# Kernel optimization log

Measured on AMD Instinct MI355X. Metric: run time of the kernel, lower is better.

The kernel has to match this reference:

```python
"""Hybrid YOCO-style decoder trunk: DEPTH//2 chunked causal gMLP (spatial-gating) layers, then DEPTH-DEPTH//2 multi-head latent attention layers that all read one shared K/V.

Shared K/V: the compressed latent, the rotary key, and the per-head keys and values are computed once from the residual stream after the last gMLP layer.
Conditioning: every sub-layer (and the shared K/V path) is modulated by an adaLN shift/scale, and each residual add uses an adaLN gate from c.

Inputs:  x (BATCH, SEQ, D_MODEL) float32, c (BATCH, D_MODEL) float32, plus the weights.
Output:  (BATCH, SEQ, D_MODEL).
"""
import jax, jax.numpy as jnp
from jax import lax

D_MODEL = 2048
BATCH = 4
SEQ = 8192
DEPTH = 4

N_A_LAYERS = DEPTH // 2
N_B_LAYERS = DEPTH - N_A_LAYERS
GM_WIDTH = 2 * D_MODEL
GM_GROUPS = 16
GM_GROUP_DIM = GM_WIDTH // GM_GROUPS
CHUNK = 128
N_HEADS = 16
QK_NOPE_DIM = 128
QK_ROPE_DIM = 64
V_HEAD_DIM = 128
Q_LORA_RANK = 512
KV_LORA_RANK = 512
ATTN_WIDTH = N_HEADS * V_HEAD_DIM
ROPE_THETA = 10000.0
Q_BLOCK = 128
EPS = 1e-6


def rms_norm(x, g):
    xf = x.astype(jnp.float32)
    y = xf * lax.rsqrt(jnp.mean(xf * xf, axis=-1, keepdims=True) + EPS)
    return (y * g.astype(jnp.float32)).astype(x.dtype)


def layer_norm(x, g, b):
    xf = x.astype(jnp.float32)
    mu = jnp.mean(xf, axis=-1, keepdims=True)
    xc = xf - mu
    y = xc * lax.rsqrt(jnp.mean(xc * xc, axis=-1, keepdims=True) + EPS)
    return (y * g.astype(jnp.float32) + b.astype(jnp.float32)).astype(x.dtype)


def ada_mod(c, w, b):
    return (jax.nn.silu(c) @ w + b)[:, None, :]


def rope_tables(seq_len):
    pos = jnp.arange(seq_len, dtype=jnp.float32)
    inv_freq = ROPE_THETA ** (-jnp.arange(0, QK_ROPE_DIM, 2, dtype=jnp.float32) / QK_ROPE_DIM)
    ang = pos[:, None] * inv_freq[None, :]
    return jnp.cos(ang), jnp.sin(ang)


def apply_rope(x, cos, sin):
    xf = x.astype(jnp.float32)
    x1, x2 = jnp.split(xf, 2, axis=-1)
    return jnp.concatenate([x1 * cos - x2 * sin, x2 * cos + x1 * sin], axis=-1).astype(x.dtype)


def gmlp_mixer(h, w_in, ln_g, ln_b, w_s, b_s, w_out):
    B, S, _ = h.shape
    u, v, z = jnp.split(h @ w_in, 3, axis=-1)
    u = jax.nn.gelu(u)
    v = layer_norm(jax.nn.gelu(v), ln_g, ln_b)
    causal = jnp.tril(jnp.ones((CHUNK, CHUNK), dtype=bool))
    ws = jnp.where(causal, w_s, 0.0).astype(v.dtype)
    vc = v.reshape(B, S // CHUNK, CHUNK, GM_GROUPS, GM_GROUP_DIM)
    mixed = jnp.einsum('gts,bnsgc->bntgc', ws, vc) + b_s.T[None, None, :, :, None].astype(v.dtype)
    y = u * mixed.reshape(B, S, GM_WIDTH) * jax.nn.silu(z)
    return y @ w_out


def mla_shared_kv(h, w_dkv, g_kva, w_ukv, g_kn, g_kr, cos, sin):
    B, S, _ = h.shape
    c_kv, k_r = jnp.split(h @ w_dkv, [KV_LORA_RANK], axis=-1)
    c_kv = rms_norm(c_kv, g_kva)
    kv = (c_kv @ w_ukv).reshape(B, S, N_HEADS, QK_NOPE_DIM + V_HEAD_DIM)
    k_nope, v = jnp.split(kv, [QK_NOPE_DIM], axis=-1)
    k_nope = rms_norm(k_nope, g_kn)
    k_rope = apply_rope(rms_norm(k_r, g_kr), cos, sin)
    return k_nope, k_rope, v


def causal_block_attention(q_nope, q_rope, k_nope, k_rope, v):
    B, S, H, _ = q_nope.shape
    nb = S // Q_BLOCK
    scale = (QK_NOPE_DIM + QK_ROPE_DIM) ** -0.5
    qn = q_nope.reshape(B, nb, Q_BLOCK, H, QK_NOPE_DIM).transpose(1, 0, 2, 3, 4)
    qr = q_rope.reshape(B, nb, Q_BLOCK, H, QK_ROPE_DIM).transpose(1, 0, 2, 3, 4)
    k_pos = jnp.arange(S)

    def block(args):
        qn_b, qr_b, i = args
        s = (jnp.einsum('bqhd,bkhd->bhqk', qn_b, k_nope)
             + jnp.einsum('bqhr,bkr->bhqk', qr_b, k_rope)).astype(jnp.float32) * scale
        q_pos = i * Q_BLOCK + jnp.arange(Q_BLOCK)
        s = jnp.where(k_pos[None, :] <= q_pos[:, None], s, -jnp.inf)
        p = jax.nn.softmax(s, axis=-1).astype(v.dtype)
        return jnp.einsum('bhqk,bkhd->bqhd', p, v)

    o = lax.map(block, (qn, qr, jnp.arange(nb)))
    return o.transpose(1, 0, 2, 3, 4).reshape(B, S, H, V_HEAD_DIM)


def mla_mixer(h, k_nope, k_rope, v, w_in, g_qa, w_uq, g_qn, g_qr, w_out, cos, sin):
    B, S, _ = h.shape
    c_q, z = jnp.split(h @ w_in, [Q_LORA_RANK], axis=-1)
    q = (rms_norm(c_q, g_qa) @ w_uq).reshape(B, S, N_HEADS, QK_NOPE_DIM + QK_ROPE_DIM)
    q_nope, q_rope = jnp.split(q, [QK_NOPE_DIM], axis=-1)
    q_nope = rms_norm(q_nope, g_qn)
    q_rope = apply_rope(rms_norm(q_rope, g_qr), cos[:, None, :], sin[:, None, :])
    o = causal_block_attention(q_nope, q_rope, k_nope, k_rope, v)
    y = o.reshape(B, S, ATTN_WIDTH) * jax.nn.silu(z)
    return y @ w_out


def setup_inputs(seed: int = 0) -> dict:
    key = jax.random.key(seed)
    ks = iter(jax.random.split(key, 32))
    D = D_MODEL

    def nrm(shape, std):
        return std * jax.random.normal(next(ks), shape, jnp.float32)

    return {
        "x": nrm((BATCH, SEQ, D), 1.0),
        "c": nrm((BATCH, D), 1.0),
        "ada_w": nrm((DEPTH, D, 3 * D), 0.5 * D ** -0.5),
        "ada_b": nrm((DEPTH, 3 * D), 0.02),
        "norm_g": 1.0 + nrm((DEPTH, D), 0.02),
        "a_w_in": nrm((N_A_LAYERS, D, 3 * GM_WIDTH), D ** -0.5),
        "a_ln_g": 1.0 + nrm((N_A_LAYERS, GM_WIDTH), 0.02),
        "a_ln_b": nrm((N_A_LAYERS, GM_WIDTH), 0.02),
        "a_w_s": nrm((N_A_LAYERS, GM_GROUPS, CHUNK, CHUNK), CHUNK ** -0.5),
        "a_b_s": 1.0 + nrm((N_A_LAYERS, GM_GROUPS, CHUNK), 0.1),
        "a_w_out": nrm((N_A_LAYERS, GM_WIDTH, D), GM_WIDTH ** -0.5),
        "kv_ada_w": nrm((D, 2 * D), 0.5 * D ** -0.5),
        "kv_ada_b": nrm((2 * D,), 0.02),
        "kv_norm_g": 1.0 + nrm((D,), 0.02),
        "kv_w_dkv": nrm((D, KV_LORA_RANK + QK_ROPE_DIM), D ** -0.5),
        "kv_g_kva": 1.0 + nrm((KV_LORA_RANK,), 0.02),
        "kv_w_ukv": nrm((KV_LORA_RANK, N_HEADS * (QK_NOPE_DIM + V_HEAD_DIM)), KV_LORA_RANK ** -0.5),
        "kv_g_kn": 1.0 + nrm((QK_NOPE_DIM,), 0.02),
        "kv_g_kr": 1.0 + nrm((QK_ROPE_DIM,), 0.02),
        "b_w_in": nrm((N_B_LAYERS, D, Q_LORA_RANK + ATTN_WIDTH), D ** -0.5),
        "b_g_qa": 1.0 + nrm((N_B_LAYERS, Q_LORA_RANK), 0.02),
        "b_w_uq": nrm((N_B_LAYERS, Q_LORA_RANK, N_HEADS * (QK_NOPE_DIM + QK_ROPE_DIM)), Q_LORA_RANK ** -0.5),
        "b_g_qn": 1.0 + nrm((N_B_LAYERS, QK_NOPE_DIM), 0.02),
        "b_g_qr": 1.0 + nrm((N_B_LAYERS, QK_ROPE_DIM), 0.02),
        "b_w_out": nrm((N_B_LAYERS, ATTN_WIDTH, D), ATTN_WIDTH ** -0.5),
    }


def reference(x, c, ada_w, ada_b, norm_g, a_w_in, a_ln_g, a_ln_b, a_w_s, a_b_s, a_w_out,
              kv_ada_w, kv_ada_b, kv_norm_g, kv_w_dkv, kv_g_kva, kv_w_ukv, kv_g_kn, kv_g_kr,
              b_w_in, b_g_qa, b_w_uq, b_g_qn, b_g_qr, b_w_out):
    cos, sin = rope_tables(x.shape[1])
    k_nope = k_rope = v = None
    for i in range(DEPTH):
        if i == N_A_LAYERS:
            kv_shift, kv_scale = jnp.split(ada_mod(c, kv_ada_w, kv_ada_b), 2, axis=-1)
            h_kv = rms_norm(x, kv_norm_g) * (1.0 + kv_scale) + kv_shift
            k_nope, k_rope, v = mla_shared_kv(h_kv, kv_w_dkv, kv_g_kva, kv_w_ukv, kv_g_kn, kv_g_kr, cos, sin)
        shift, scale, gate = jnp.split(ada_mod(c, ada_w[i], ada_b[i]), 3, axis=-1)
        h = rms_norm(x, norm_g[i]) * (1.0 + scale) + shift
        if i < N_A_LAYERS:
            out = gmlp_mixer(h, a_w_in[i], a_ln_g[i], a_ln_b[i], a_w_s[i], a_b_s[i], a_w_out[i])
        else:
            j = i - N_A_LAYERS
            out = mla_mixer(h, k_nope, k_rope, v, b_w_in[j], b_g_qa[j], b_w_uq[j], b_g_qn[j],
                            b_g_qr[j], b_w_out[j], cos, sin)
        x = x + gate * out
    return x
```

## Files before the change

### kernel.hip

```cpp
#include <hip/hip_runtime.h>
#include <hip/hip_cooperative_groups.h>
#include <cstdio>
#include <cstdint>
namespace cg = cooperative_groups;

#ifndef PHSEL
#define PHSEL 0xFFFF
#endif
#ifndef REP_ATTN
#define REP_ATTN 1
#endif
#ifndef REP_AIN
#define REP_AIN 1
#endif
#ifndef REP_GEMM
#define REP_GEMM 1
#endif
#ifndef REP_LIGHT
#define REP_LIGHT 1
#endif
#ifndef MK_SINGLE
#define MK_SINGLE 1
#endif

typedef unsigned short bf16_t;
typedef short bf16x8 __attribute__((ext_vector_type(8)));
typedef float f32x2 __attribute__((ext_vector_type(2)));
typedef float f32x4 __attribute__((ext_vector_type(4)));
typedef float f32x16 __attribute__((ext_vector_type(16)));
typedef unsigned u32x4 __attribute__((ext_vector_type(4)));
typedef unsigned u32x2 __attribute__((ext_vector_type(2)));
#define LAS __attribute__((address_space(3)))
#define GAS __attribute__((address_space(1)))
// ... 66 lines not shown
    __syncthreads();
    if (TID == 0) {
        const unsigned G = gridDim.x, g = (unsigned)BID & 7u;
        const unsigned cnt = (G + 7u - g) >> 3;
        const unsigned ngrp = G < 8u ? G : 8u;
        __builtin_amdgcn_fence(__ATOMIC_RELEASE, "agent");
        const unsigned old = __hip_atomic_fetch_add(bar + 64 * (1 + g), 1u, __ATOMIC_RELAXED, __HIP_MEMORY_SCOPE_AGENT);
        if (old + 1u == cnt * epoch) {
            __builtin_amdgcn_fence(__ATOMIC_ACQ_REL, "agent");
            __hip_atomic_fetch_add(bar, 1u, __ATOMIC_RELAXED, __HIP_MEMORY_SCOPE_AGENT);
        }
        while (__hip_atomic_load(bar, __ATOMIC_RELAXED, __HIP_MEMORY_SCOPE_AGENT) < ngrp * epoch) __builtin_amdgcn_s_sleep(1);
        __builtin_amdgcn_fence(__ATOMIC_ACQUIRE, "agent");
    }
    __syncthreads();
}

namespace pg8 {
constexpr int BM = 256, BK = 64, HALF = 128, HTB = HALF * BK * 2, STAGE_BYTES = 8 * HTB, NXCD = 8, WGM = 8;
__host__ __device__ __forceinline__ int lds_byte(int r, int c) { const int st = (r >> 4) * 2 + (c >> 5), rr = r & 15, cc = c & 31, ob = rr * 64 + cc * 2; return st * 1024 + (ob ^ (((ob >> 9) & 1) << 5)); }
__host__ __device__ __forceinline__ void stage_rc(int b, int& R, int& C) { const int st = b / 1024, sb = b % 1024, swz = sb ^ (((sb >> 9) & 1) << 5); R = (st >> 1) * 16 + swz / 64; C = (st & 1) * 32 + (swz % 64) / 2; }
__host__ __device__ __forceinline__ int perm32(int rho) { const int n = rho >> 4, i = rho & 15; return 8 * (i >> 2) + 4 * n + (i & 3); }
struct Unit { int pm, pn; };
struct Gemm { const bf16_t* A; const bf16_t* Bt; int M, N, K; };
struct StaticOrder {
    int nM, nN, nwg, G, c;
    __host__ __device__ void init(int M, int N, int G_, int c_) { nM = M / BM; nN = N / BM; nwg = nM * nN; G = G_; c = c_; }
    __host__ __device__ bool next(int i, Unit& u) const {
        const long L = (long)i * G + c; if (L >= nwg) return false;
        int wgid = (int)L; { const int q = nwg / NXCD, r = nwg % NXCD, xcd = wgid % NXCD, off = wgid / NXCD; wgid = (xcd < r ? xcd * (q + 1) : r * (q + 1) + (xcd - r) * q) + off; }
        const int nig = WGM * nN, gid = wgid / nig, fm = gid * WGM, gsz = (nM - fm) < WGM ? (nM - fm) : WGM;
        u.pm = fm + ((wgid % nig) % gsz); u.pn = (wgid % nig) / gsz; return true;
    }
    __device__ __forceinline__ void a_ready(const Unit&) const {}
    __device__ __forceinline__ void done(const Unit&) const {}
};

template <class Epi, class Sched>
__device__ __forceinline__ void gemm_phase(const int TID, LAS unsigned char* lds, const Gemm g, const Sched& S, const Epi& E) {
    const int tid = TID, wid = __builtin_amdgcn_readfirstlane(tid >> 6), lane = tid & 63, wr = wid >> 2, wc = wid & 3, fr = lane & 15, fq = lane >> 4;
    const int K = g.K, nt = K / BK;
    unsigned voffA[2], voffB[2];
#pragma unroll
    for (int i = 0; i < 2; ++i) { int R, C; stage_rc(tid * 16 + i * 8192, R, C); const int Rb = Epi::PERM ? ((R & ~31) + perm32(R & 31)) : R;
        voffA[i] = (unsigned)(R * K + C) * 2u; voffB[i] = (unsigned)(Rb * K + C) * 2u; }
    const size_t kstep = (size_t)(BK * 2);
    const size_t hstep = (size_t)HALF * K * 2;
    const size_t tstep = 2 * hstep;
    const unsigned ldsw = (unsigned)wid * 1024u;
    const int aoff = lds_byte(wr * 64 + fr, fq * 8), boff = lds_byte(wc * 32 + fr, fq * 8);
#define PG8_SA(b, h) (((b) * 2 + (h)) * HTB)
#define PG8_SB(b, h) ((4 + (b) * 2 + (h)) * HTB)
#define PG8_STAGE(bufoff, gbase, voff) do { _Pragma("unroll") for (int _i = 0; _i < 2; ++_i) \
        __builtin_amdgcn_global_load_lds((const unsigned*)((const char*)(gbase) + (voff)[_i]), (LAS unsigned*)(lds + (bufoff) + ldsw + _i * 8192), 16, 0, 0); } while (0)
#define PG8_LDA(dst, b, h) do { _Pragma("unroll") for (int m = 0; m < 4; ++m) _Pragma("unroll") for (int k = 0; k < 2; ++k) dst[m][k] = *(const LAS bf16x8*)(lds + PG8_SA(b, h) + aoff + m * 2048 + k * 1024); } while (0)
#define PG8_LDB(dst, b, h) do { _Pragma("unroll") for (int n = 0; n < 2; ++n) _Pragma("unroll") for (int k = 0; k < 2; ++k) dst[n][k] = *(const LAS bf16x8*)(lds + PG8_SB(b, h) + boff + n * 2048 + k * 1024); } while (0)
#define PG8_MMA(ai, bj, At, Bt) do { __builtin_amdgcn_s_setprio(1); _Pragma("unroll") for (int m = 0; m < 4; ++m) _Pragma("unroll") for (int n = 0; n < 2; ++n) _Pragma("unroll") for (int k = 0; k < 2; ++k) \
        acc[ai][bj][m][n] = __builtin_amdgcn_mfma_f32_16x16x32_bf16(Bt[n][k], At[m][k], acc[ai][bj][m][n], 0, 0, 0); __builtin_amdgcn_s_setprio(0); } while (0)
#define PG8_WAIT_V(n) asm volatile("s_waitcnt vmcnt(" #n ")" ::: "memory")
#define PG8_WAIT_L(n) asm volatile("s_waitcnt lgkmcnt(" #n ")" ::: "memory")
#define PG8_BAR __builtin_amdgcn_s_barrier()
#define PG8_SCHED __builtin_amdgcn_sched_barrier(0)
    Unit cur, nxt; int ui = 0;
    if (!S.next(0, cur)) return;
    f32x4 acc[2][2][4][2];
#pragma unroll
    for (int a = 0; a < 2; ++a)
#pragma unroll
        for (int b = 0; b < 2; ++b)
#pragma unroll
            for (int m = 0; m < 4; ++m)
#pragma unroll
                for (int n = 0; n < 2; ++n) acc[a][b][m][n] = (f32x4){0.f, 0.f, 0.f, 0.f};
    bf16x8 At[4][2], B0[2][2], B1[2][2];
    const char* cA = (const char*)g.A + (size_t)cur.pm * tstep; const char* cB = (const char*)g.Bt + (size_t)cur.pn * tstep;
    S.a_ready(cur);
    PG8_STAGE(PG8_SB(0, 0), cB, voffB); PG8_STAGE(PG8_SA(0, 0), cA, voffA); PG8_STAGE(PG8_SB(0, 1), cB + hstep, voffB); PG8_STAGE(PG8_SA(0, 1), cA + hstep, voffA);
    if (wr == 1) PG8_BAR;
    PG8_WAIT_V(4); PG8_BAR;
    PG8_STAGE(PG8_SB(1, 0), cB + kstep, voffB); PG8_STAGE(PG8_SA(1, 0), cA + kstep, voffA); PG8_STAGE(PG8_SB(1, 1), cB + hstep + kstep, voffB);
    PG8_WAIT_V(6); PG8_BAR;
    for (;;) {
        const bool has_next = S.next(ui + 1, nxt);
        const char* nA = has_next ? (const char*)g.A + (size_t)nxt.pm * tstep : cA; const char* nB = has_next ? (const char*)g.Bt + (size_t)nxt.pn * tstep : cB;
        for (int t = 0; t < nt; t += 2) {
            const bool last = (t == nt - 2);
            const char* a1 = cA + (size_t)(t + 1) * kstep;
            const char* a2 = last ? nA : cA + (size_t)(t + 2) * kstep; const char* b2 = last ? nB : cB + (size_t)(t + 2) * kstep;
            const char* a3 = a2 + kstep; const char* b3 = b2 + kstep;
            if (last && has_next) S.a_ready(nxt);
            PG8_LDB(B0, 0, 0); PG8_SCHED; PG8_LDA(At, 0, 0); PG8_STAGE(PG8_SA(1, 1), a1 + hstep, voffA);
            PG8_WAIT_L(8); PG8_BAR; PG8_WAIT_L(0); PG8_MMA(0, 0, At, B0); PG8_BAR; PG8_SCHED;
            PG8_LDB(B1, 0, 1); PG8_STAGE(PG8_SB(0, 0), b2, voffB);
            PG8_BAR; PG8_WAIT_L(0); PG8_MMA(0, 1, At, B1); PG8_BAR;
            PG8_LDA(At, 0, 1); PG8_STAGE(PG8_SA(0, 0), a2, voffA);
            PG8_BAR; PG8_WAIT_L(0); PG8_MMA(1, 0, At, B0); PG8_BAR; PG8_SCHED;
            PG8_STAGE(PG8_SB(0, 1), b2 + hstep, voffB);
            PG8_WAIT_V(6); PG8_BAR; PG8_MMA(1, 1, At, B1); PG8_BAR;
            PG8_LDB(B0, 1, 0); PG8_SCHED; PG8_LDA(At, 1, 0); PG8_STAGE(PG8_SA(0, 1), a2 + hstep, voffA);
            PG8_WAIT_L(8); PG8_BAR; PG8_WAIT_L(0); PG8_MMA(0, 0, At, B0); PG8_BAR; PG8_SCHED;
            PG8_LDB(B1, 1, 1); PG8_STAGE(PG8_SB(1, 0), b3, voffB);
            PG8_BAR; PG8_WAIT_L(0); PG8_MMA(0, 1, At, B1); PG8_BAR;
            PG8_LDA(At, 1, 1); PG8_STAGE(PG8_SA(1, 0), a3, voffA);
            PG8_BAR; PG8_WAIT_L(0); PG8_MMA(1, 0, At, B0); PG8_BAR; PG8_SCHED;
            PG8_STAGE(PG8_SB(1, 1), b3 + hstep, voffB);
            PG8_WAIT_V(6); PG8_BAR; PG8_MMA(1, 1, At, B1); PG8_BAR;
        }
        E(acc, cur, wr, wc, fr, fq);
        if (!has_next) break;
#pragma unroll
        for (int a = 0; a < 2; ++a)
#pragma unroll
            for (int b = 0; b < 2; ++b)
#pragma unroll
                for (int m = 0; m < 4; ++m)
#pragma unroll
                    for (int n = 0; n < 2; ++n) acc[a][b][m][n] = (f32x4){0.f, 0.f, 0.f, 0.f};
        cur = nxt; cA = nA; cB = nB; ++ui;
    }
    PG8_WAIT_V(0);
    if (wr == 0) PG8_BAR;
    PG8_BAR;
// ... 13 lines not shown

struct EpiUZ {
    static constexpr bool PERM = true;
    bf16_t* P;
    __device__ __forceinline__ void operator()(const f32x4 (&acc)[2][2][4][2], const Unit& u, int wr, int wc, int fr_, int fq_) const {
        int fr = fr_, fq = fq_; asm volatile("" : "+v"(fr), "+v"(fq));
        const int row0 = u.pm * 256 + wr * 64 + fr;
        const int col = u.pn * 128 + wc * 32 + 8 * fq;
#pragma unroll
        for (int ai = 0; ai < 2; ++ai)
#pragma unroll
            for (int m = 0; m < 4; ++m) {
                const size_t row = (size_t)(row0 + ai * 128 + m * 16);
                float r[8];
#pragma unroll
                for (int n = 0; n < 2; ++n)
#pragma unroll
                    for (int i = 0; i < 4; ++i) {
                        const float uu = acc[ai][0][m][n][i], zz = acc[ai][1][m][n][i];
                        const float eu = __builtin_amdgcn_exp2f(-2.302208198f * (uu * (1.0f + 0.044715f * uu * uu)));
                        const float ez = __builtin_amdgcn_exp2f(-1.4426950408889634f * zz);
                        r[4 * n + i] = (uu * zz) * __builtin_amdgcn_rcpf((1.0f + eu) * (1.0f + ez));
                    }
                *(u32x4*)(P + row * GMW + col) = pack8f(r);
            }
    }
};
struct EpiGVT {
    static constexpr bool PERM = true;
    bf16_t* GVT; float* stats;
    __device__ __forceinline__ void operator()(const f32x4 (&acc)[2][2][4][2], const Unit& u, int wr, int wc, int fr_, int fq_) const {
        int fr = fr_, fq = fq_; asm volatile("" : "+v"(fr), "+v"(fq));
        const int row0 = u.pm * 256 + wr * 64 + fr;
        const int tok0 = u.pn * 256 + wc * 32 + 8 * fq;
        float s[16], ss[16];
#pragma unroll
        for (int j = 0; j < 16; ++j) { s[j] = 0.f; ss[j] = 0.f; }
#pragma unroll
        for (int ai = 0; ai < 2; ++ai)
#pragma unroll
            for (int m = 0; m < 4; ++m) {
                const size_t row = (size_t)(row0 + ai * 128 + m * 16);
#pragma unroll
                for (int bj = 0; bj < 2; ++bj) {
                    float r[8];
#pragma unroll
                    for (int n = 0; n < 2; ++n)
// ... 151 lines not shown
            for (int n = 0; n < 2; ++n) {
                const int tb = u.pn * 256 + bj * 128 + wc * 32 + 16 * n;
                const int tok0 = tb + 4 * fq;
                f32x4 rs;
#pragma unroll
                for (int i = 0; i < 4; ++i) {
                    const f32x4 a = *(const f32x4*)(ssq + (size_t)(tok0 + i) * 8), b = *(const f32x4*)(ssq + (size_t)(tok0 + i) * 8 + 4);
                    rs[i] = rsqrtf((a[0] + a[1] + a[2] + a[3] + b[0] + b[1] + b[2] + b[3]) * (1.0f / 512.0f) + EPS);
                }
                const int pos0 = tb + 4 * pg;
#pragma unroll
                for (int ai = 0; ai < 2; ++ai)
#pragma unroll
                    for (int m = 0; m < 4; ++m) {
                        const size_t row = (size_t)(row0 + ai * 128 + m * 16);
                        const f32x4 v = acc[ai][bj][m][n] * rs;
                        u32x2 o = {cvt_pk_bf16(v[0], v[1]), cvt_pk_bf16(v[2], v[3])};
                        *(u32x2*)(VT + row * T + pos0) = o;
                    }
            }
    }
};

template <class Epi> __device__ __forceinline__ void run_gemm(const int TID, const int BID, LAS unsigned char* lds, const bf16_t* A, const bf16_t* Bt, int M, int N, int K, const Epi& E) {
    pg8::Gemm g{A, Bt, M, N, K}; pg8::StaticOrder S; S.init(M, N, (int)gridDim.x, (int)BID);
    pg8::gemm_phase<Epi, pg8::StaticOrder>(TID, lds, g, S, E);
}

struct Params {
    const float* in[25];
    float* out;
    unsigned char* ws;
    int ph_lo, ph_hi;
};
enum { I_X = 0, I_C, I_ADA_W, I_ADA_B, I_NORM_G, I_A_W_IN, I_A_LN_G, I_A_LN_B, I_A_W_S, I_A_B_S, I_A_W_OUT, I_KV_ADA_W, I_KV_ADA_B, I_KV_NORM_G, I_KV_W_DKV, I_KV_G_KVA,
       I_KV_W_UKV, I_KV_G_KN, I_KV_G_KR, I_B_W_IN, I_B_G_QA, I_B_W_UQ, I_B_G_QN, I_B_G_QR, I_B_W_OUT };

__device__ __forceinline__ void conv_tile(const int TID, unsigned char* shm, const float* src, int ldsrc, int srccol0, int K, int k0, bf16_t* dst, int n0, const float* scale) {
    float* tile = (float*)shm;
    const int tid = TID;
    {
        const int kk = tid >> 4, c4 = tid & 15;
        f32x4 v[8];
#pragma unroll
        for (int i = 0; i < 8; ++i) {
            v[i] = (f32x4){0.f, 0.f, 0.f, 0.f};
            if (srccol0 >= 0) v[i] = *(const f32x4*)(src + (size_t)(k0 + kk + 32 * i) * ldsrc + srccol0 + 4 * c4);
        }
// ... 130 lines not shown
        for (int o = 32; o >= 1; o >>= 1) ss += __shfl_xor(ss, o);
        const float rs = rsqrtf(ss * (1.0f / 2048.0f) + EPS);
#pragma unroll
        for (int i = 0; i < 8; ++i) {
            const int k = 4 * (lane + 64 * i);
            const f32x4 gg = *(const f32x4*)(g1 + k), sc = *(const f32x4*)(sc1 + (size_t)b * ld1 + k), sh = *(const f32x4*)(sh1 + (size_t)b * ld1 + k);
            const f32x4 o = (v[i] * rs) * gg * (sc + 1.0f) + sh;
            u32x2 w = {cvt_pk_bf16(o[0], o[1]), cvt_pk_bf16(o[2], o[3])};
            *(u32x2*)(h1 + (size_t)row * DM + k) = w;
        }
        if (h2) {
#pragma unroll
            for (int i = 0; i < 8; ++i) {
                const int k = 4 * (lane + 64 * i);
                const f32x4 gg = *(const f32x4*)(g2 + k), sc = *(const f32x4*)(sc2 + (size_t)b * ld2 + k), sh = *(const f32x4*)(sh2 + (size_t)b * ld2 + k);
                const f32x4 o = (v[i] * rs) * gg * (sc + 1.0f) + sh;
                u32x2 w = {cvt_pk_bf16(o[0], o[1]), cvt_pk_bf16(o[2], o[3])};
                *(u32x2*)(h2 + (size_t)row * DM + k) = w;
            }
        }
    }
}

__device__ __forceinline__ void phase_mix(const int TID, const int BID, unsigned char* shm, bf16_t* P, const bf16_t* GVT, const float* stats, const bf16_t* ws16, const float* b_s, const float* ln_g, const float* ln_b) {
    constexpr int LD = 136;
    bf16_t* VTl = (bf16_t*)shm;
    bf16_t* WsL = (bf16_t*)(shm + 256 * LD * 2);
    float* st = (float*)(shm + 256 * LD * 2 + 128 * LD * 2);
    const int tid = TID, lane = tid & 63, wid = tid >> 6, l15 = lane & 15, l4 = lane >> 4;
    for (int chunk = BID; chunk < T / 128; chunk += gridDim.x) {
        const int t0 = chunk * 128;
        __syncthreads();
        if (tid < 128) {
            const f32x4* sp = (const f32x4*)(stats + (size_t)(t0 + tid) * 64);
            float s = 0.f, ss = 0.f;
#pragma unroll
            for (int i = 0; i < 16; ++i) { const f32x4 v = sp[i]; s += v[0] + v[2]; ss += v[1] + v[3]; }
            const float mean = s * (1.0f / 4096.0f);
            const float var = ss * (1.0f / 4096.0f) - mean * mean;
            st[2 * tid] = mean; st[2 * tid + 1] = rsqrtf(fmaxf(var, 0.f) + EPS);
        }
        __syncthreads();
        for (int g = 0; g < 16; ++g) {
#pragma unroll
            for (int i = 0; i < 4; ++i) {
                const int id = tid + 512 * i, t = id >> 4, s8 = (id & 15) * 8;
                *(u32x4*)(WsL + t * LD + s8) = *(const u32x4*)(ws16 + ((size_t)g * 128 + t) * 128 + s8);
// ... 14 lines not shown
                }
                *(u32x4*)(VTl + c * LD + s8) = pack8f(r);
            }
            __syncthreads();
            f32x4 acc[2][8];
#pragma unroll
            for (int cb = 0; cb < 2; ++cb)
#pragma unroll
                for (int tb = 0; tb < 8; ++tb) acc[cb][tb] = (f32x4){0.f, 0.f, 0.f, 0.f};
#pragma unroll
            for (int ks = 0; ks < 4; ++ks) {
                bf16x8 vf[2];
#pragma unroll
                for (int cb = 0; cb < 2; ++cb) vf[cb] = *(const bf16x8*)(VTl + (wid * 32 + cb * 16 + l15) * LD + ks * 32 + l4 * 8);
#pragma unroll
                for (int tb = 0; tb < 8; ++tb) {
                    if (tb >= 2 * ks) {
                        const bf16x8 wf = *(const bf16x8*)(WsL + (tb * 16 + l15) * LD + ks * 32 + l4 * 8);
#pragma unroll
                        for (int cb = 0; cb < 2; ++cb) acc[cb][tb] = __builtin_amdgcn_mfma_f32_16x16x32_bf16(vf[cb], wf, acc[cb][tb], 0, 0, 0);
                    }
                }
            }
#pragma unroll
            for (int tb = 0; tb < 8; ++tb) {
                const int t = tb * 16 + l15;
                const float bs = b_s[g * 128 + t];
#pragma unroll
                for (int cb = 0; cb < 2; ++cb) {
                    bf16_t* pp = P + (size_t)(t0 + t) * GMW + g * 256 + wid * 32 + cb * 16 + l4 * 4;
                    const u32x2 pv = *(const u32x2*)pp;
                    const f32x4 a = acc[cb][tb];
                    u32x2 o = {cvt_pk_bf16(bflo(pv[0]) * (a[0] + bs), bfhi(pv[0]) * (a[1] + bs)), cvt_pk_bf16(bflo(pv[1]) * (a[2] + bs), bfhi(pv[1]) * (a[3] + bs))};
                    *(u32x2*)pp = o;
                }
            }
            __syncthreads();
        }
    }
}

__device__ __forceinline__ void phase_kpost(const int TID, const int BID, bf16_t* KN, const float* KRAW, bf16_t* KROPE, const float* g_kn, const float* g_kr, const float* cosT, const float* sinT) {
    const int lane = TID & 63, wid = TID >> 6;
    const int gw = BID * 8 + wid, nw = gridDim.x * 8;
    {
        const int sub = lane >> 4, l16 = lane & 15;
        const f32x4 ga = *(const f32x4*)(g_kn + l16 * 8), gb = *(const f32x4*)(g_kn + l16 * 8 + 4);
        const size_t nrows = (size_t)T * 16;
        for (size_t r = (size_t)gw * 4 + sub; r < nrows; r += (size_t)nw * 4) {
            u32x4* pp = (u32x4*)(KN + r * 128 + l16 * 8);
            const u32x4 raw = *pp;
            float v[8]; float ss = 0.f;
#pragma unroll
            for (int q = 0; q < 4; ++q) { v[2 * q] = bflo(raw[q]); v[2 * q + 1] = bfhi(raw[q]); ss += v[2 * q] * v[2 * q] + v[2 * q + 1] * v[2 * q + 1]; }
            ss += __shfl_xor(ss, 1); ss += __shfl_xor(ss, 2); ss += __shfl_xor(ss, 4); ss += __shfl_xor(ss, 8);
            const float rs = rsqrtf(ss * (1.0f / 128.0f) + EPS);
#pragma unroll
            for (int e = 0; e < 8; ++e) v[e] = v[e] * rs * (e < 4 ? ga[e & 3] : gb[e & 3]);
            *pp = pack8f(v);
        }
    }
    {
        const float gk = g_kr[lane];
        for (int t = gw; t < T; t += nw) {
            const float x = KRAW[(size_t)t * 64 + lane];
            float ss = x * x;
#pragma unroll
            for (int o = 32; o >= 1; o >>= 1) ss += __shfl_xor(ss, o);
            const float y = x * rsqrtf(ss * (1.0f / 64.0f) + EPS) * gk;
            const float other = __shfl_xor(y, 32);
            const int pos = t & (SEQ - 1), i = lane & 31;
            const float c = cosT[pos * 32 + i], s = sinT[pos * 32 + i];
            const float o = lane < 32 ? (y * c - other * s) : (y * c + other * s);
            KROPE[(size_t)t * 64 + lane] = (bf16_t)(cvt_pk_bf16(o, 0.f) & 0xffffu);
        }
    }
}

__device__ __forceinline__ void phase_attn(const int TID, const int BID, unsigned char* shm, const bf16_t* Q, const bf16_t* KN, const bf16_t* KR, const bf16_t* VT, const bf16_t* Zs, bf16_t* Y,
                                           const float* g_qn, const float* g_qr, const float* cosT, const float* sinT) {
    constexpr int KROWB = 400, VROWB = 144, KBYTES = 64 * KROWB, BUFB = KBYTES + 128 * VROWB;
    const int tid = TID, wid = __builtin_amdgcn_readfirstlane(tid >> 6), lane = tid & 63, lq = lane & 31, hi = lane >> 5;
    const int kn_r = tid >> 4, kn_c = tid & 15;
    const int kr_r = tid >> 3, kr_c = tid & 7;
    const int v_r = tid >> 3, v_c = tid & 7;
    const unsigned koff = kn_r * 2048 + kn_c * 8, roff = kr_r * 64 + kr_c * 8, voff = (unsigned)v_r * T + v_c * 8;
    const int kfrag = lq * KROWB + hi * 16;
    const int vfrag = KBYTES + lq * VROWB + hi * 16;
    for (int item = BID; item < 1024; item += gridDim.x) {
        const int bh = item >> 4, pr = item & 15, b = bh >> 4, h = bh & 15;
        const int tokb = b * SEQ;
        for (int half = 0; half < 2; ++half) {
            const int qb = half == 0 ? (31 - pr) : pr;
            const int q0 = qb * 256, nt = 4 * (qb + 1);
            int lqo = lq, hio = hi; asm volatile("" : "+v"(lqo), "+v"(hio));
            const int qrow = q0 + wid * 32 + lq;
            const int qrow_o = q0 + wid * 32 + lqo;
// ... 164 lines not shown
                for (int g4 = 0; g4 < 4; ++g4) {
                    bf16_t* pp = yp + db * 32 + g4 * 8;
                    const u32x2 zv = *(const u32x2*)(zp + db * 32 + g4 * 8);
                    u32x2 o = {cvt_pk_bf16(O[db][4 * g4 + 0] * inv * bflo(zv[0]), O[db][4 * g4 + 1] * inv * bfhi(zv[0])),
                               cvt_pk_bf16(O[db][4 * g4 + 2] * inv * bflo(zv[1]), O[db][4 * g4 + 3] * inv * bfhi(zv[1]))};
                    *(u32x2*)pp = o;
                }
        }
    }
}

enum { PH_PREP = 0, PH_NORM_A0, PH_AIN0, PH_MIX0, PH_AOUT0, PH_NORM_A1, PH_AIN1, PH_MIX1, PH_AOUT1, PH_NORM_KV, PH_DKV_BIN0, PH_UKV_UQ0, PH_KPOST, PH_ATTN0, PH_BOUT0,
       PH_NORM_B1, PH_BIN1, PH_UQ1, PH_ATTN1, PH_BOUT1, NPH };
#if REP_GEMM == 2
#define RG_(x) x, x,
#else
#define RG_(x) x,
#endif
#if REP_AIN == 2
#define RI_(x) x, x,
#else
#define RI_(x) x,
#endif
#if REP_ATTN == 2
#define RA_(x) x, x,
#else
#define RA_(x) x,
#endif
#if REP_LIGHT == 2
#define RL_(x) x, x,
#else
#define RL_(x) x,
#endif
__device__ const unsigned char g_seq[] = { RL_(PH_PREP) RL_(PH_NORM_A0) RI_(PH_AIN0) PH_MIX0, RG_(PH_AOUT0) RL_(PH_NORM_A1) RI_(PH_AIN1) PH_MIX1, PH_AOUT1, RL_(PH_NORM_KV) RG_(PH_DKV_BIN0) RG_(PH_UKV_UQ0)
                                           PH_KPOST, RA_(PH_ATTN0) PH_BOUT0, RL_(PH_NORM_B1) RG_(PH_BIN1) RG_(PH_UQ1) RA_(PH_ATTN1) PH_BOUT1 };
constexpr int NSEQ = (int)sizeof(g_seq);

__global__ void __launch_bounds__(512, 2) mega(Params p) {
    extern __shared__ __attribute__((aligned(16))) unsigned char shm[];
    LAS unsigned char* lds = (LAS unsigned char*)shm;
    for (int pi = p.ph_lo; pi < p.ph_hi; ++pi) {
        const int ph = g_seq[pi];
        int TID = threadIdx.x, BID = blockIdx.x; unsigned char* ws = p.ws;
        asm volatile("" : "+v"(TID), "+s"(BID));
        const float* mod = (const float*)(ws + WS_MOD);
        const float* kvmod = (const float*)(ws + WS_KVMOD);
        const float* cosT = (const float*)(ws + WS_COS);
        const float* sinT = (const float*)(ws + WS_SIN);
        switch (ph) {
#if PHSEL & 1
        case PH_PREP: phase_prep(TID, BID, p, ws, shm); break;
#endif
#if PHSEL & 2
        case PH_NORM_A0: case PH_NORM_A1: case PH_NORM_B1: {
            const int l = ph == PH_NORM_A0 ? 0 : (ph == PH_NORM_A1 ? 1 : 3);
            const float* x = l == 0 ? p.in[I_X] : p.out;
            const float* m = mod + (size_t)l * 4 * 6144;
            phase_norm(TID, BID, x, p.in[I_NORM_G] + l * DM, m, m + 2048, 6144, (bf16_t*)(ws + WA_H), nullptr, nullptr, nullptr, 0, nullptr);
        } break;
#endif
#if PHSEL & 4
        case PH_NORM_KV: {
            const float* m = mod + (size_t)2 * 4 * 6144;
            phase_norm(TID, BID, p.out, p.in[I_NORM_G] + 2 * DM, m, m + 2048, 6144, (bf16_t*)(ws + WB_H), p.in[I_KV_NORM_G], kvmod, kvmod + 2048, 4096, (bf16_t*)(ws + WB_HKV));
        } break;
#endif
#if PHSEL & 8
        case PH_AIN0: case PH_AIN1: {
            const int l = ph == PH_AIN0 ? 0 : 1;
            const bf16_t* W = (const bf16_t*)(ws + WS_WINA) + (size_t)l * 12288 * 2048;
            EpiUZ E{(bf16_t*)(ws + WA_P)};
            run_gemm(TID, BID, lds, (const bf16_t*)(ws + WA_H), W, T, 8192, 2048, E);
            EpiGVT E2{(bf16_t*)(ws + WA_GVT), (float*)(ws + WA_STATS)};
            run_gemm(TID, BID, lds, W + (size_t)8192 * 2048, (const bf16_t*)(ws + WA_H), 4096, T, 2048, E2);
        } break;
#endif
#if PHSEL & 16
        case PH_MIX0: case PH_MIX1: {
            const int l = ph == PH_MIX0 ? 0 : 1;
            phase_mix(TID, BID, shm, (bf16_t*)(ws + WA_P), (const bf16_t*)(ws + WA_GVT), (const float*)(ws + WA_STATS), (const bf16_t*)(ws + WS_WS16) + (size_t)l * 16 * 128 * 128, p.in[I_A_B_S] + l * 16 * 128,
                      p.in[I_A_LN_G] + l * GMW, p.in[I_A_LN_B] + l * GMW);
        } break;
#endif
#if PHSEL & 32
        case PH_AOUT0: case PH_AOUT1: case PH_BOUT0: case PH_BOUT1: {
            const int l = ph == PH_AOUT0 ? 0 : (ph == PH_AOUT1 ? 1 : (ph == PH_BOUT0 ? 2 : 3));
            const float* xin = l == 0 ? p.in[I_X] : p.out;
            EpiRes E{xin, p.out, mod + (size_t)l * 4 * 6144 + 4096, 6144};
            const bf16_t* A = l < 2 ? (const bf16_t*)(ws + WA_P) : (const bf16_t*)(ws + WB_Y);
            const bf16_t* Bt = l < 2 ? (const bf16_t*)(ws + WS_WOUTA) + (size_t)l * 2048 * 4096 : (const bf16_t*)(ws + WS_WOUTB) + (size_t)(l - 2) * 2048 * 2048;
            run_gemm(TID, BID, lds, A, Bt, T, 2048, l < 2 ? 4096 : 2048, E);
        } break;
#endif
#if PHSEL & 64
        case PH_DKV_BIN0: case PH_BIN1: {
            if (ph == PH_DKV_BIN0) {
                EpiLat<0> E{(bf16_t*)(ws + WB_CKV), (float*)(ws + WB_SSQKV), (float*)(ws + WB_KRAW), nullptr};
                run_gemm(TID, BID, lds, (const bf16_t*)(ws + WB_HKV), (const bf16_t*)(ws + WS_WDKV), T, 768, 2048, E);
            }
            const int j = ph == PH_DKV_BIN0 ? 0 : 1;
            EpiLat<1> E{(bf16_t*)(ws + WB_CQ), (float*)(ws + WB_SSQQ), nullptr, (bf16_t*)(ws + WB_Z)};
            run_gemm(TID, BID, lds, (const bf16_t*)(ws + WB_H), (const bf16_t*)(ws + WS_WINB) + (size_t)j * 2560 * 2048, T, 2560, 2048, E);
        } break;
#endif
#if PHSEL & 128
        case PH_UKV_UQ0: case PH_UQ1: {
            if (ph == PH_UKV_UQ0) {
                EpiScaled E{(bf16_t*)(ws + WB_KN), 2048, (const float*)(ws + WB_SSQKV)};
                run_gemm(TID, BID, lds, (const bf16_t*)(ws + WB_CKV), (const bf16_t*)(ws + WS_WKN), T, 2048, 512, E);
                EpiVT E2{(bf16_t*)(ws + WB_VT), (const float*)(ws + WB_SSQKV)};
                run_gemm(TID, BID, lds, (const bf16_t*)(ws + WS_WV), (const bf16_t*)(ws + WB_CKV), 2048, T, 512, E2);
            }
            const int j = ph == PH_UKV_UQ0 ? 0 : 1;
            EpiScaled E{(bf16_t*)(ws + WB_Q), 3072, (const float*)(ws + WB_SSQQ)};
            run_gemm(TID, BID, lds, (const bf16_t*)(ws + WB_CQ), (const bf16_t*)(ws + WS_WUQ) + (size_t)j * 3072 * 512, T, 3072, 512, E);
        } break;
#endif
#if PHSEL & 256
        case PH_KPOST:
            phase_kpost(TID, BID, (bf16_t*)(ws + WB_KN), (const float*)(ws + WB_KRAW), (bf16_t*)(ws + WB_KROPE), p.in[I_KV_G_KN], p.in[I_KV_G_KR], cosT, sinT);
            break;
#endif
#if PHSEL & 512
        case PH_ATTN0: case PH_ATTN1: {
            const int j = ph == PH_ATTN0 ? 0 : 1;
            phase_attn(TID, BID, shm, (const bf16_t*)(ws + WB_Q), (const bf16_t*)(ws + WB_KN), (const bf16_t*)(ws + WB_KROPE), (const bf16_t*)(ws + WB_VT), (const bf16_t*)(ws + WB_Z), (bf16_t*)(ws + WB_Y),
                       p.in[I_B_G_QN] + j * 128, p.in[I_B_G_QR] + j * 64, cosT, sinT);
        } break;
#endif
        default: break;
        }
        if (pi + 1 < p.ph_hi) {
            if (pi == p.ph_lo) cg::this_grid().sync();
            else grid_bar((unsigned*)(p.ws + WS_BAR), (unsigned)(pi - p.ph_lo), TID, BID);
        }
    }
}

extern "C" void kernel_launch(void* const* d_in, const int* in_sizes, int n_in, void* d_out, int out_size, void* d_ws, size_t ws_size, hipStream_t stream) {
    static int grid = 0;
    if (grid == 0) {
        if (n_in != 25 || ws_size < WS_NEED) { fprintf(stderr, "kernel_launch: unexpected n_in %d / ws %zu (need %zu)\n", n_in, ws_size, (size_t)WS_NEED); grid = -1; return; }
        int dev = 0, cus = 0, per_cu = 0;
// ... 25 lines not shown
```

Measured before the change: 10.63 ms.

## Store gMLP activations column-blocked, stage mix output via LDS, batch kpost loads

The gMLP gate epilogue now writes P in a column-blocked layout of 64-wide panels, [col/64][T][64], and the GEMM gains a separate A row stride and k-step so AOUT reads this layout. phase_mix stages its spatial-gating result in LDS and then does coalesced 16-byte read-multiply-write passes over P. This replaces the earlier strided 8-byte updates. phase_kpost batches four rows of loads before computing to raise memory-level parallelism, and the GEMM group-M swizzle changes from 8 to 4. A REP_MIX debug path with an identity flag is also added, but it is off by default.

```diff
diff --git a/kernel.hip b/kernel.hip
--- a/kernel.hip
+++ b/kernel.hip
@@ -9,6 +9,9 @@
 #endif
 #ifndef REP_ATTN
 #define REP_ATTN 1
+#endif
+#ifndef REP_MIX
+#define REP_MIX 1
 #endif
 #ifndef REP_AIN
 #define REP_AIN 1
@@ -121,14 +124,14 @@
 __host__ __device__ __forceinline__ void stage_rc(int b, int& R, int& C) { const int st = b / 1024, sb = b % 1024, swz = sb ^ (((sb >> 9) & 1) << 5); R = (st >> 1) * 16 + swz / 64; C = (st & 1) * 32 + (swz % 64) / 2; }
 __host__ __device__ __forceinline__ int perm32(int rho) { const int n = rho >> 4, i = rho & 15; return 8 * (i >> 2) + 4 * n + (i & 3); }
 struct Unit { int pm, pn; };
-struct Gemm { const bf16_t* A; const bf16_t* Bt; int M, N, K; };
+struct Gemm { const bf16_t* A; const bf16_t* Bt; int M, N, K; int a_rs; size_t a_kstep; };
 struct StaticOrder {
-    int nM, nN, nwg, G, c;
-    __host__ __device__ void init(int M, int N, int G_, int c_) { nM = M / BM; nN = N / BM; nwg = nM * nN; G = G_; c = c_; }
+    int nM, nN, nwg, G, c, wgm;
+    __host__ __device__ void init(int M, int N, int G_, int c_, int wgm_) { nM = M / BM; nN = N / BM; nwg = nM * nN; G = G_; c = c_; wgm = wgm_; }
     __host__ __device__ bool next(int i, Unit& u) const {
         const long L = (long)i * G + c; if (L >= nwg) return false;
         int wgid = (int)L; { const int q = nwg / NXCD, r = nwg % NXCD, xcd = wgid % NXCD, off = wgid / NXCD; wgid = (xcd < r ? xcd * (q + 1) : r * (q + 1) + (xcd - r) * q) + off; }
-        const int nig = WGM * nN, gid = wgid / nig, fm = gid * WGM, gsz = (nM - fm) < WGM ? (nM - fm) : WGM;
+        const int nig = wgm * nN, gid = wgid / nig, fm = gid * wgm, gsz = (nM - fm) < wgm ? (nM - fm) : wgm;
         u.pm = fm + ((wgid % nig) % gsz); u.pn = (wgid % nig) / gsz; return true;
     }
     __device__ __forceinline__ void a_ready(const Unit&) const {}
@@ -142,10 +145,10 @@
     unsigned voffA[2], voffB[2];
 #pragma unroll
     for (int i = 0; i < 2; ++i) { int R, C; stage_rc(tid * 16 + i * 8192, R, C); const int Rb = Epi::PERM ? ((R & ~31) + perm32(R & 31)) : R;
-        voffA[i] = (unsigned)(R * K + C) * 2u; voffB[i] = (unsigned)(Rb * K + C) * 2u; }
-    const size_t kstep = (size_t)(BK * 2);
-    const size_t hstep = (size_t)HALF * K * 2;
-    const size_t tstep = 2 * hstep;
+        voffA[i] = (unsigned)(R * g.a_rs + C) * 2u; voffB[i] = (unsigned)(Rb * K + C) * 2u; }
+    const size_t kstep = (size_t)(BK * 2), kstepA = g.a_kstep;
+    const size_t hstep = (size_t)HALF * K * 2, hstepA = (size_t)HALF * g.a_rs * 2;
+    const size_t tstep = 2 * hstep, tstepA = 2 * hstepA;
     const unsigned ldsw = (unsigned)wid * 1024u;
     const int aoff = lds_byte(wr * 64 + fr, fq * 8), boff = lds_byte(wc * 32 + fr, fq * 8);
 #define PG8_SA(b, h) (((b) * 2 + (h)) * HTB)
@@ -172,23 +175,23 @@
 #pragma unroll
                 for (int n = 0; n < 2; ++n) acc[a][b][m][n] = (f32x4){0.f, 0.f, 0.f, 0.f};
     bf16x8 At[4][2], B0[2][2], B1[2][2];
-    const char* cA = (const char*)g.A + (size_t)cur.pm * tstep; const char* cB = (const char*)g.Bt + (size_t)cur.pn * tstep;
+    const char* cA = (const char*)g.A + (size_t)cur.pm * tstepA; const char* cB = (const char*)g.Bt + (size_t)cur.pn * tstep;
     S.a_ready(cur);
-    PG8_STAGE(PG8_SB(0, 0), cB, voffB); PG8_STAGE(PG8_SA(0, 0), cA, voffA); PG8_STAGE(PG8_SB(0, 1), cB + hstep, voffB); PG8_STAGE(PG8_SA(0, 1), cA + hstep, voffA);
+    PG8_STAGE(PG8_SB(0, 0), cB, voffB); PG8_STAGE(PG8_SA(0, 0), cA, voffA); PG8_STAGE(PG8_SB(0, 1), cB + hstep, voffB); PG8_STAGE(PG8_SA(0, 1), cA + hstepA, voffA);
     if (wr == 1) PG8_BAR;
     PG8_WAIT_V(4); PG8_BAR;
-    PG8_STAGE(PG8_SB(1, 0), cB + kstep, voffB); PG8_STAGE(PG8_SA(1, 0), cA + kstep, voffA); PG8_STAGE(PG8_SB(1, 1), cB + hstep + kstep, voffB);
+    PG8_STAGE(PG8_SB(1, 0), cB + kstep, voffB); PG8_STAGE(PG8_SA(1, 0), cA + kstepA, voffA); PG8_STAGE(PG8_SB(1, 1), cB + hstep + kstep, voffB);
     PG8_WAIT_V(6); PG8_BAR;
     for (;;) {
         const bool has_next = S.next(ui + 1, nxt);
-        const char* nA = has_next ? (const char*)g.A + (size_t)nxt.pm * tstep : cA; const char* nB = has_next ? (const char*)g.Bt + (size_t)nxt.pn * tstep : cB;
+        const char* nA = has_next ? (const char*)g.A + (size_t)nxt.pm * tstepA : cA; const char* nB = has_next ? (const char*)g.Bt + (size_t)nxt.pn * tstep : cB;
         for (int t = 0; t < nt; t += 2) {
             const bool last = (t == nt - 2);
-            const char* a1 = cA + (size_t)(t + 1) * kstep;
-            const char* a2 = last ? nA : cA + (size_t)(t + 2) * kstep; const char* b2 = last ? nB : cB + (size_t)(t + 2) * kstep;
-            const char* a3 = a2 + kstep; const char* b3 = b2 + kstep;
+            const char* a1 = cA + (size_t)(t + 1) * kstepA;
+            const char* a2 = last ? nA : cA + (size_t)(t + 2) * kstepA; const char* b2 = last ? nB : cB + (size_t)(t + 2) * kstep;
+            const char* a3 = a2 + kstepA; const char* b3 = b2 + kstep;
             if (last && has_next) S.a_ready(nxt);
-            PG8_LDB(B0, 0, 0); PG8_SCHED; PG8_LDA(At, 0, 0); PG8_STAGE(PG8_SA(1, 1), a1 + hstep, voffA);
+            PG8_LDB(B0, 0, 0); PG8_SCHED; PG8_LDA(At, 0, 0); PG8_STAGE(PG8_SA(1, 1), a1 + hstepA, voffA);
             PG8_WAIT_L(8); PG8_BAR; PG8_WAIT_L(0); PG8_MMA(0, 0, At, B0); PG8_BAR; PG8_SCHED;
             PG8_LDB(B1, 0, 1); PG8_STAGE(PG8_SB(0, 0), b2, voffB);
             PG8_BAR; PG8_WAIT_L(0); PG8_MMA(0, 1, At, B1); PG8_BAR;
@@ -196,7 +199,7 @@
             PG8_BAR; PG8_WAIT_L(0); PG8_MMA(1, 0, At, B0); PG8_BAR; PG8_SCHED;
             PG8_STAGE(PG8_SB(0, 1), b2 + hstep, voffB);
             PG8_WAIT_V(6); PG8_BAR; PG8_MMA(1, 1, At, B1); PG8_BAR;
-            PG8_LDB(B0, 1, 0); PG8_SCHED; PG8_LDA(At, 1, 0); PG8_STAGE(PG8_SA(0, 1), a2 + hstep, voffA);
+            PG8_LDB(B0, 1, 0); PG8_SCHED; PG8_LDA(At, 1, 0); PG8_STAGE(PG8_SA(0, 1), a2 + hstepA, voffA);
             PG8_WAIT_L(8); PG8_BAR; PG8_WAIT_L(0); PG8_MMA(0, 0, At, B0); PG8_BAR; PG8_SCHED;
             PG8_LDB(B1, 1, 1); PG8_STAGE(PG8_SB(1, 0), b3, voffB);
             PG8_BAR; PG8_WAIT_L(0); PG8_MMA(0, 1, At, B1); PG8_BAR;
@@ -256,7 +259,7 @@
                         const float ez = __builtin_amdgcn_exp2f(-1.4426950408889634f * zz);
                         r[4 * n + i] = (uu * zz) * __builtin_amdgcn_rcpf((1.0f + eu) * (1.0f + ez));
                     }
-                *(u32x4*)(P + row * GMW + col) = pack8f(r);
+                *(u32x4*)(P + ((size_t)(col >> 6) * T + row) * 64 + (col & 63)) = pack8f(r);
             }
     }
 };
@@ -454,8 +457,8 @@
     }
 };
 
-template <class Epi> __device__ __forceinline__ void run_gemm(const int TID, const int BID, LAS unsigned char* lds, const bf16_t* A, const bf16_t* Bt, int M, int N, int K, const Epi& E) {
-    pg8::Gemm g{A, Bt, M, N, K}; pg8::StaticOrder S; S.init(M, N, (int)gridDim.x, (int)BID);
+template <class Epi> __device__ __forceinline__ void run_gemm(const int TID, const int BID, LAS unsigned char* lds, const bf16_t* A, const bf16_t* Bt, int M, int N, int K, const Epi& E, const bool a_blocked = false) {
+    pg8::Gemm g{A, Bt, M, N, K, a_blocked ? 64 : K, a_blocked ? (size_t)M * 128 : (size_t)128}; pg8::StaticOrder S; S.init(M, N, (int)gridDim.x, (int)BID, 4);
     pg8::gemm_phase<Epi, pg8::StaticOrder>(TID, lds, g, S, E);
 }
 
@@ -632,7 +635,7 @@
     }
 }
 
-__device__ __forceinline__ void phase_mix(const int TID, const int BID, unsigned char* shm, bf16_t* P, const bf16_t* GVT, const float* stats, const bf16_t* ws16, const float* b_s, const float* ln_g, const float* ln_b) {
+__device__ __forceinline__ void phase_mix(const int TID, const int BID, unsigned char* shm, bf16_t* P, const bf16_t* GVT, const float* stats, const bf16_t* ws16, const float* b_s, const float* ln_g, const float* ln_b, const bool ident) {
     constexpr int LD = 136;
     bf16_t* VTl = (bf16_t*)shm;
     bf16_t* WsL = (bf16_t*)(shm + 256 * LD * 2);
@@ -693,57 +696,85 @@
                     }
                 }
             }
-#pragma unroll
-            for (int tb = 0; tb < 8; ++tb) {
-                const int t = tb * 16 + l15;
-                const float bs = b_s[g * 128 + t];
-#pragma unroll
-                for (int cb = 0; cb < 2; ++cb) {
-                    bf16_t* pp = P + (size_t)(t0 + t) * GMW + g * 256 + wid * 32 + cb * 16 + l4 * 4;
-                    const u32x2 pv = *(const u32x2*)pp;
-                    const f32x4 a = acc[cb][tb];
-                    u32x2 o = {cvt_pk_bf16(bflo(pv[0]) * (a[0] + bs), bfhi(pv[0]) * (a[1] + bs)), cvt_pk_bf16(bflo(pv[1]) * (a[2] + bs), bfhi(pv[1]) * (a[3] + bs))};
-                    *(u32x2*)pp = o;
-                }
-            }
             __syncthreads();
-        }
-    }
-}
-
-__device__ __forceinline__ void phase_kpost(const int TID, const int BID, bf16_t* KN, const float* KRAW, bf16_t* KROPE, const float* g_kn, const float* g_kr, const float* cosT, const float* sinT) {
+            {
+                bf16_t* OutL = (bf16_t*)shm;
+#pragma unroll
+                for (int tb = 0; tb < 8; ++tb) {
+                    const int t = tb * 16 + l15;
+                    const float bs = b_s[g * 128 + t];
+#pragma unroll
+                    for (int cb = 0; cb < 2; ++cb) {
+                        const f32x4 a = acc[cb][tb];
+                        u32x2 o = {cvt_pk_bf16(a[0] + bs, a[1] + bs), cvt_pk_bf16(a[2] + bs, a[3] + bs)};
+                        *(u32x2*)(OutL + t * 264 + wid * 32 + cb * 16 + l4 * 4) = o;
+                    }
+                }
+                __syncthreads();
+#pragma unroll
+                for (int i = 0; i < 8; ++i) {
+                    const int id = tid + 512 * i, blk = id >> 10, t = (id >> 3) & 127, c8 = (id & 7) * 8;
+                    bf16_t* pp = P + ((size_t)(g * 4 + blk) * T + t0 + t) * 64 + c8;
+                    const u32x4 pv = *(const u32x4*)pp;
+                    const u32x4 mv = *(const u32x4*)(OutL + t * 264 + blk * 64 + c8);
+                    u32x4 o;
+#pragma unroll
+                    for (int q = 0; q < 4; ++q) o[q] = ident ? (pv[q] | (mv[q] & 0u)) : cvt_pk_bf16(bflo(pv[q]) * bflo(mv[q]), bfhi(pv[q]) * bfhi(mv[q]));
+                    *(u32x4*)pp = o;
+                }
+            }
+            __syncthreads();
+        }
+    }
+}
+
+__device__ __forceinline__ void phase_kpost(const int TID, const int BID, bf16_t* KN, const float* KRAW, bf16_t* KROPE, const float* g_kn, const float* g_kr, const float* cosT, const float* sinT, const bool ident) {
     const int lane = TID & 63, wid = TID >> 6;
     const int gw = BID * 8 + wid, nw = gridDim.x * 8;
     {
         const int sub = lane >> 4, l16 = lane & 15;
         const f32x4 ga = *(const f32x4*)(g_kn + l16 * 8), gb = *(const f32x4*)(g_kn + l16 * 8 + 4);
         const size_t nrows = (size_t)T * 16;
-        for (size_t r = (size_t)gw * 4 + sub; r < nrows; r += (size_t)nw * 4) {
-            u32x4* pp = (u32x4*)(KN + r * 128 + l16 * 8);
-            const u32x4 raw = *pp;
-            float v[8]; float ss = 0.f;
-#pragma unroll
-            for (int q = 0; q < 4; ++q) { v[2 * q] = bflo(raw[q]); v[2 * q + 1] = bfhi(raw[q]); ss += v[2 * q] * v[2 * q] + v[2 * q + 1] * v[2 * q + 1]; }
-            ss += __shfl_xor(ss, 1); ss += __shfl_xor(ss, 2); ss += __shfl_xor(ss, 4); ss += __shfl_xor(ss, 8);
-            const float rs = rsqrtf(ss * (1.0f / 128.0f) + EPS);
-#pragma unroll
-            for (int e = 0; e < 8; ++e) v[e] = v[e] * rs * (e < 4 ? ga[e & 3] : gb[e & 3]);
-            *pp = pack8f(v);
+        for (size_t r0 = (size_t)gw * 4 + sub; r0 < nrows; r0 += (size_t)nw * 16) {
+            u32x4 raw[4];
+#pragma unroll
+            for (int u = 0; u < 4; ++u) { const size_t r = r0 + (size_t)u * nw * 4; if (r < nrows) raw[u] = *(const u32x4*)(KN + r * 128 + l16 * 8); }
+#pragma unroll
+            for (int u = 0; u < 4; ++u) {
+                const size_t r = r0 + (size_t)u * nw * 4;
+                float v[8]; float ss = 0.f;
+#pragma unroll
+                for (int q = 0; q < 4; ++q) { v[2 * q] = bflo(raw[u][q]); v[2 * q + 1] = bfhi(raw[u][q]); ss += v[2 * q] * v[2 * q] + v[2 * q + 1] * v[2 * q + 1]; }
+                ss += __shfl_xor(ss, 1); ss += __shfl_xor(ss, 2); ss += __shfl_xor(ss, 4); ss += __shfl_xor(ss, 8);
+                const float rs = rsqrtf(ss * (1.0f / 128.0f) + EPS);
+#pragma unroll
+                for (int e = 0; e < 8; ++e) v[e] = v[e] * rs * (e < 4 ? ga[e & 3] : gb[e & 3]);
+                if (r < nrows) *(u32x4*)(KN + r * 128 + l16 * 8) = ident ? raw[u] : pack8f(v);
+            }
         }
     }
     {
         const float gk = g_kr[lane];
-        for (int t = gw; t < T; t += nw) {
-            const float x = KRAW[(size_t)t * 64 + lane];
-            float ss = x * x;
-#pragma unroll
-            for (int o = 32; o >= 1; o >>= 1) ss += __shfl_xor(ss, o);
-            const float y = x * rsqrtf(ss * (1.0f / 64.0f) + EPS) * gk;
-            const float other = __shfl_xor(y, 32);
-            const int pos = t & (SEQ - 1), i = lane & 31;
-            const float c = cosT[pos * 32 + i], s = sinT[pos * 32 + i];
-            const float o = lane < 32 ? (y * c - other * s) : (y * c + other * s);
-            KROPE[(size_t)t * 64 + lane] = (bf16_t)(cvt_pk_bf16(o, 0.f) & 0xffffu);
+        for (int t0 = gw; t0 < T; t0 += nw * 4) {
+            float xs[4];
+#pragma unroll
+            for (int u = 0; u < 4; ++u) { const int t = t0 + u * nw; xs[u] = t < T ? KRAW[(size_t)t * 64 + lane] : 0.f; }
+#pragma unroll
+            for (int u = 0; u < 4; ++u) {
+                const int t = t0 + u * nw;
+                const float x = xs[u];
+                float ss = x * x;
+#pragma unroll
+                for (int o = 32; o >= 1; o >>= 1) ss += __shfl_xor(ss, o);
+                const float y = x * rsqrtf(ss * (1.0f / 64.0f) + EPS) * gk;
+                const float other = __shfl_xor(y, 32);
+                const int pos = t & (SEQ - 1), i = lane & 31;
+                if (t < T) {
+                    const float c = cosT[pos * 32 + i], s = sinT[pos * 32 + i];
+                    const float o = lane < 32 ? (y * c - other * s) : (y * c + other * s);
+                    KROPE[(size_t)t * 64 + lane] = (bf16_t)(cvt_pk_bf16(o, 0.f) & 0xffffu);
+                }
+            }
         }
     }
 }
@@ -954,6 +985,11 @@
 #else
 #define RI_(x) x,
 #endif
+#if REP_MIX == 2
+#define RM_(x) x, (x) | 0x80,
+#else
+#define RM_(x) x,
+#endif
 #if REP_ATTN == 2
 #define RA_(x) x, x,
 #else
@@ -964,15 +1000,15 @@
 #else
 #define RL_(x) x,
 #endif
-__device__ const unsigned char g_seq[] = { RL_(PH_PREP) RL_(PH_NORM_A0) RI_(PH_AIN0) PH_MIX0, RG_(PH_AOUT0) RL_(PH_NORM_A1) RI_(PH_AIN1) PH_MIX1, PH_AOUT1, RL_(PH_NORM_KV) RG_(PH_DKV_BIN0) RG_(PH_UKV_UQ0)
-                                           PH_KPOST, RA_(PH_ATTN0) PH_BOUT0, RL_(PH_NORM_B1) RG_(PH_BIN1) RG_(PH_UQ1) RA_(PH_ATTN1) PH_BOUT1 };
+__device__ const unsigned char g_seq[] = { RL_(PH_PREP) RL_(PH_NORM_A0) RI_(PH_AIN0) RM_(PH_MIX0) RG_(PH_AOUT0) RL_(PH_NORM_A1) RI_(PH_AIN1) RM_(PH_MIX1) PH_AOUT1, RL_(PH_NORM_KV) RG_(PH_DKV_BIN0) RG_(PH_UKV_UQ0)
+                                           RM_(PH_KPOST) RA_(PH_ATTN0) PH_BOUT0, RL_(PH_NORM_B1) RG_(PH_BIN1) RG_(PH_UQ1) RA_(PH_ATTN1) PH_BOUT1 };
 constexpr int NSEQ = (int)sizeof(g_seq);
 
 __global__ void __launch_bounds__(512, 2) mega(Params p) {
     extern __shared__ __attribute__((aligned(16))) unsigned char shm[];
     LAS unsigned char* lds = (LAS unsigned char*)shm;
     for (int pi = p.ph_lo; pi < p.ph_hi; ++pi) {
-        const int ph = g_seq[pi];
+        const int phv = g_seq[pi]; const int ph = phv & 0x7f; const bool ident = (phv & 0x80) != 0;
         int TID = threadIdx.x, BID = blockIdx.x; unsigned char* ws = p.ws;
         asm volatile("" : "+v"(TID), "+s"(BID));
         const float* mod = (const float*)(ws + WS_MOD);
@@ -1011,7 +1047,7 @@
         case PH_MIX0: case PH_MIX1: {
             const int l = ph == PH_MIX0 ? 0 : 1;
             phase_mix(TID, BID, shm, (bf16_t*)(ws + WA_P), (const bf16_t*)(ws + WA_GVT), (const float*)(ws + WA_STATS), (const bf16_t*)(ws + WS_WS16) + (size_t)l * 16 * 128 * 128, p.in[I_A_B_S] + l * 16 * 128,
-                      p.in[I_A_LN_G] + l * GMW, p.in[I_A_LN_B] + l * GMW);
+                      p.in[I_A_LN_G] + l * GMW, p.in[I_A_LN_B] + l * GMW, ident);
         } break;
 #endif
 #if PHSEL & 32
@@ -1021,7 +1057,7 @@
             EpiRes E{xin, p.out, mod + (size_t)l * 4 * 6144 + 4096, 6144};
             const bf16_t* A = l < 2 ? (const bf16_t*)(ws + WA_P) : (const bf16_t*)(ws + WB_Y);
             const bf16_t* Bt = l < 2 ? (const bf16_t*)(ws + WS_WOUTA) + (size_t)l * 2048 * 4096 : (const bf16_t*)(ws + WS_WOUTB) + (size_t)(l - 2) * 2048 * 2048;
-            run_gemm(TID, BID, lds, A, Bt, T, 2048, l < 2 ? 4096 : 2048, E);
+            run_gemm(TID, BID, lds, A, Bt, T, 2048, l < 2 ? 4096 : 2048, E, l < 2);
         } break;
 #endif
 #if PHSEL & 64
@@ -1050,7 +1086,7 @@
 #endif
 #if PHSEL & 256
         case PH_KPOST:
-            phase_kpost(TID, BID, (bf16_t*)(ws + WB_KN), (const float*)(ws + WB_KRAW), (bf16_t*)(ws + WB_KROPE), p.in[I_KV_G_KN], p.in[I_KV_G_KR], cosT, sinT);
+            phase_kpost(TID, BID, (bf16_t*)(ws + WB_KN), (const float*)(ws + WB_KRAW), (bf16_t*)(ws + WB_KROPE), p.in[I_KV_G_KN], p.in[I_KV_G_KR], cosT, sinT, ident);
             break;
 #endif
 #if PHSEL & 512
```

Measured after the change: 10.47 ms. No clear change (-1.5%).
